# Performance work log

Hardware: AMD Instinct MI355X
Metric: run time of the kernel (lower is better)

## Reference

```python
import math
import jax, jax.numpy as jnp
from jax import lax
import numpy as np

D_MODEL = 1024
BATCH = 8
SEQ = 2048
DEPTH = 2

MOBA_HEADS = 8
HEAD_DIM = 64
MOBA_BLOCK = 256
MOBA_TOPK = 3
MOBA_Q_CHUNK = 16
MLA_HEADS = 8
MLA_Q_LORA = 384
MLA_KV_LORA = 256
MLA_NOPE = 64
MLA_ROPE = 32
MLA_V = 64
ROPE_THETA = 10000.0
DIFF_HEADS = 4
DIFF_QK = 64
DIFF_V = 2 * DIFF_QK
PLE_DIM = 256
Q_BLOCK = 128
NORM_EPS = 1e-5
NEG = -1e30

MOBA_W = MOBA_HEADS * HEAD_DIM
MLA_W = MLA_HEADS * MLA_V
DIFF_W = DIFF_HEADS * DIFF_V
DIFF_QK_W = DIFF_HEADS * 2 * DIFF_QK
IN_SIZES = (MOBA_W, MOBA_W, MOBA_W, MOBA_W,
            MLA_Q_LORA, MLA_KV_LORA, MLA_ROPE, MLA_W,
            DIFF_QK_W, DIFF_QK_W, DIFF_W, DIFF_W)
IN_WIDTH = sum(IN_SIZES)
N_BRANCH = 3
ALPHA = (2 * DEPTH) ** 0.25
BETA = (8 * DEPTH) ** -0.25


def _split_points():
    return [int(v) for v in np.cumsum(np.array(IN_SIZES))[:-1]]


def _alibi_slopes():
    n = MOBA_HEADS + DIFF_HEADS
    s = 2.0 ** (-8.0 * (np.arange(n) + 1) / n)
    diff_idx = np.arange(DIFF_HEADS) * (n // DIFF_HEADS)
    moba_idx = np.setdiff1d(np.arange(n), diff_idx)
    return (jnp.asarray(s[moba_idx], dtype=jnp.float32),
            jnp.asarray(s[diff_idx], dtype=jnp.float32))


def _rmsnorm(x, g, eps=1e-6):
    xf = x.astype(jnp.float32)
    y = xf * lax.rsqrt(jnp.mean(xf * xf, axis=-1, keepdims=True) + eps)
    return (y * g.astype(jnp.float32)).astype(x.dtype)


def _layernorm(x, g, b):
    xf = x.astype(jnp.float32)
    mu = jnp.mean(xf, axis=-1, keepdims=True)
    var = jnp.mean(jnp.square(xf - mu), axis=-1, keepdims=True)
    y = (xf - mu) * lax.rsqrt(var + NORM_EPS)
    return (y * g.astype(jnp.float32) + b.astype(jnp.float32)).astype(x.dtype)


def _rope(t, pos):
    d = t.shape[-1]
    freqs = ROPE_THETA ** (-jnp.arange(0, d, 2, dtype=jnp.float32) / d)
    ang = pos.astype(jnp.float32)[:, None] * freqs[None, :]
    cos, sin = jnp.cos(ang), jnp.sin(ang)
    tf = t.astype(jnp.float32)
    t1, t2 = tf[..., : d // 2], tf[..., d // 2:]
    return jnp.concatenate([t1 * cos - t2 * sin, t1 * sin + t2 * cos], axis=-1).astype(t.dtype)


def _split_heads(t, n):
    B, S, _ = t.shape
    return t.reshape(B, S, n, -1).transpose(0, 2, 1, 3)


def _merge_heads(t):
    B, H, S, d = t.shape
    return t.transpose(0, 2, 1, 3).reshape(B, S, H * d)


def moba_attention(q, k, v, slopes):
    B, H, S, dh = q.shape
    blk = MOBA_BLOCK
    nb = -(-S // blk)
    s_pad = nb * blk
    padw = ((0, 0), (0, 0), (0, s_pad - S), (0, 0))
    kp = jnp.pad(k, padw)
    vp = jnp.pad(v, padw)
    kb = kp.reshape(B, H, nb, blk, dh)
    vb = vp.reshape(B, H, nb, blk, dh)
    kmean = jnp.mean(kb.astype(jnp.float32), axis=3)
    pos = jnp.arange(S)
    gate = jnp.einsum('bhsd,bhnd->bhsn', q.astype(jnp.float32), kmean)
    past = jnp.arange(nb)[None, :] < (pos // blk)[:, None]
    gate = jnp.where(past, gate, -jnp.inf)
    kk = min(MOBA_TOPK, nb)
    _, sel = lax.top_k(gate, kk)

    C = MOBA_Q_CHUNK
    nc = S // C
    qc = q.reshape(B, H, nc, C, dh).transpose(2, 0, 1, 3, 4)
    selc = sel.reshape(B, H, nc, C, kk).transpose(2, 0, 1, 3, 4)
    bi = jnp.arange(B)[:, None, None, None]
    hi = jnp.arange(H)[None, :, None, None]
    scale = dh ** -0.5
    offs = jnp.arange(blk)

    def one(args):
        qi, si, c = args
        qpos = c * C + jnp.arange(C)
        ob = (c * C) // blk
        kg = kb[bi, hi, si]
        vg = vb[bi, hi, si]
        s_sel = jnp.einsum('bhqd,bhqjkd->bhqjk', qi, kg).astype(jnp.float32) * scale
        kpos_sel = si[..., None] * blk + offs
        dist_sel = (qpos[None, None, :, None, None] - kpos_sel).astype(jnp.float32)
        s_sel = s_sel - slopes[None, :, None, None, None] * dist_sel
        valid = jnp.arange(kk)[None, :] < (qpos // blk)[:, None]
        s_sel = jnp.where(valid[None, None, :, :, None], s_sel, NEG)
        ko = lax.dynamic_slice_in_dim(kp, ob * blk, blk, axis=2)
        vo = lax.dynamic_slice_in_dim(vp, ob * blk, blk, axis=2)
        dist_own = (qpos[:, None] - (ob * blk + offs)[None, :]).astype(jnp.float32)
        s_own = jnp.einsum('bhqd,bhkd->bhqk', qi, ko).astype(jnp.float32) * scale
        s_own = s_own - slopes[None, :, None, None] * dist_own
        s_own = jnp.where(dist_own >= 0, s_own, NEG)
        s_all = jnp.concatenate([s_sel.reshape(B, H, C, kk * blk), s_own], axis=-1)
        pr = jax.nn.softmax(s_all, axis=-1).astype(v.dtype)
        p_sel = pr[..., : kk * blk].reshape(B, H, C, kk, blk)
        p_own = pr[..., kk * blk:]
        return (jnp.einsum('bhqjk,bhqjkd->bhqd', p_sel, vg)
                + jnp.einsum('bhqk,bhkd->bhqd', p_own, vo))

    out = lax.map(one, (qc, selc, jnp.arange(nc)))
    return out.transpose(1, 2, 0, 3, 4).reshape(B, H, S, dh)


def mla_attention(q, k, v):
    B, H, S, dq = q.shape
    nq = S // Q_BLOCK
    scale = dq ** -0.5
    qb = q.reshape(B, H, nq, Q_BLOCK, dq).transpose(2, 0, 1, 3, 4)
    kpos = jnp.arange(S)

    def one(args):
        qi, i = args
        qpos = i * Q_BLOCK + jnp.arange(Q_BLOCK)
        s = jnp.einsum('bhqd,bhkd->bhqk', qi, k).astype(jnp.float32) * scale
        s = jnp.where(kpos[None, :] <= qpos[:, None], s, NEG)
        pr = jax.nn.softmax(s, axis=-1).astype(v.dtype)
        return jnp.einsum('bhqk,bhkd->bhqd', pr, v)

    out = lax.map(one, (qb, jnp.arange(nq)))
    return out.transpose(1, 2, 0, 3, 4).reshape(B, H, S, -1)


def diff_attention(q, k, v, slopes, lam):
    B, H, S = q.shape[:3]
    nq = S // Q_BLOCK
    scale = DIFF_QK ** -0.5
    qb = q.reshape(B, H, nq, Q_BLOCK, 2, DIFF_QK).transpose(2, 0, 1, 3, 4, 5)
    kpos = jnp.arange(S)

    def one(args):
        qi, i = args
        qpos = i * Q_BLOCK + jnp.arange(Q_BLOCK)
        dist = (qpos[:, None] - kpos[None, :]).astype(jnp.float32)
        s = jnp.einsum('bhqcd,bhkcd->bhcqk', qi, k).astype(jnp.float32) * scale
        s = s - slopes[None, :, None, None, None] * dist
        s = jnp.where(dist >= 0, s, NEG)
        pr = jax.nn.softmax(s, axis=-1)
        a = (pr[:, :, 0] - lam * pr[:, :, 1]).astype(v.dtype)
        return jnp.einsum('bhqk,bhkd->bhqd', a, v)

    out = lax.map(one, (qb, jnp.arange(nq)))
    return out.transpose(1, 2, 0, 3, 4).reshape(B, H, S, -1)


def _layer(x, p_i, li, w_in, gq, gkv, w_uq, w_ukv, lam_p, subln_g, w_a, w_b, w_c,
           w_m, b_m, w_o, ln_g, ln_b, w_pg, w_p, slopes_a, slopes_c):
    B, S, D = x.shape
    pos = jnp.arange(S)
    h = x @ w_in
    (a_q, a_k, a_v, a_z, b_cq, b_ckv, b_kr, b_z,
     c_q, c_k, c_v, c_z) = jnp.split(h, _split_points(), axis=-1)

    ya = moba_attention(_split_heads(a_q, MOBA_HEADS), _split_heads(a_k, MOBA_HEADS),
                        _split_heads(a_v, MOBA_HEADS), slopes_a)
    ya = _merge_heads(ya) * jax.nn.silu(a_z)

    cq = _rmsnorm(b_cq, gq)
    ckv = _rmsnorm(b_ckv, gkv)
    qh = _split_heads(cq @ w_uq, MLA_HEADS)
    q_b = jnp.concatenate([qh[..., :MLA_NOPE], _rope(qh[..., MLA_NOPE:], pos)], axis=-1)
    kvh = _split_heads(ckv @ w_ukv, MLA_HEADS)
    k_rope = _rope(b_kr[:, None], pos)
    k_b = jnp.concatenate([kvh[..., :MLA_NOPE],
                           jnp.broadcast_to(k_rope, (B, MLA_HEADS, S, MLA_ROPE))], axis=-1)
    yb = mla_attention(q_b, k_b, kvh[..., MLA_NOPE:])
    yb = _merge_heads(yb) * jax.nn.silu(b_z)

    lam_init = 0.8 - 0.6 * math.exp(-0.3 * li)
    lf = lam_p.astype(jnp.float32)
    lam = (jnp.exp(jnp.sum(lf[0] * lf[1])) - jnp.exp(jnp.sum(lf[2] * lf[3])) + lam_init)
    qc = c_q.reshape(B, S, DIFF_HEADS, 2, DIFF_QK).transpose(0, 2, 1, 3, 4)
    kc = c_k.reshape(B, S, DIFF_HEADS, 2, DIFF_QK).transpose(0, 2, 1, 3, 4)
    yc = diff_attention(qc, kc, _split_heads(c_v, DIFF_HEADS), slopes_c, lam)
    yc = _rmsnorm(yc, subln_g, eps=1e-5) * (1.0 - lam_init)
    yc = _merge_heads(yc) * jax.nn.silu(c_z)

    g = jax.nn.sigmoid(x @ w_m + b_m)
    ga, gb, gc = jnp.split(g, N_BRANCH, axis=-1)
    merged = ga * (ya @ w_a) + gb * (yb @ w_b) + gc * (yc @ w_c)
    out = merged @ w_o

    r = ALPHA * x + out
    r = r + jax.nn.sigmoid(r @ w_pg) * (p_i @ w_p)
    return _layernorm(r, ln_g, ln_b)


def setup_inputs(seed: int = 0) -> dict:
    key = jax.random.key(seed)
    ks = jax.random.split(key, 20)
    f32 = jnp.float32

    def nrm(k, shape, scale):
        return jax.random.normal(k, shape, f32) * scale

    L, D = DEPTH, D_MODEL
    return {
        'x': nrm(ks[0], (BATCH, SEQ, D), 1.0),
        'p': nrm(ks[1], (L, BATCH, SEQ, PLE_DIM), 1.0),
        'w_in': nrm(ks[2], (L, D, IN_WIDTH), D ** -0.5),
        'mla_q_norm_g': 1.0 + nrm(ks[3], (L, MLA_Q_LORA), 0.01),
        'mla_kv_norm_g': 1.0 + nrm(ks[4], (L, MLA_KV_LORA), 0.01),
        'mla_w_uq': nrm(ks[5], (L, MLA_Q_LORA, MLA_HEADS * (MLA_NOPE + MLA_ROPE)), MLA_Q_LORA ** -0.5),
        'mla_w_ukv': nrm(ks[6], (L, MLA_KV_LORA, MLA_HEADS * (MLA_NOPE + MLA_V)), MLA_KV_LORA ** -0.5),
        'diff_lambda': nrm(ks[7], (L, 4, DIFF_QK), 0.1),
        'diff_subln_g': 1.0 + nrm(ks[8], (L, DIFF_V), 0.01),
        'w_branch_a': nrm(ks[9], (L, MOBA_W, D), BETA * MOBA_W ** -0.5),
        'w_branch_b': nrm(ks[10], (L, MLA_W, D), BETA * MLA_W ** -0.5),
        'w_branch_c': nrm(ks[11], (L, DIFF_W, D), BETA * DIFF_W ** -0.5),
        'w_merge': nrm(ks[12], (L, D, N_BRANCH * D), D ** -0.5),
        'b_merge': nrm(ks[13], (L, N_BRANCH * D), 0.01),
        'w_out': nrm(ks[14], (L, D, D), BETA * D ** -0.5),
        'ln_g': 1.0 + nrm(ks[15], (L, D), 0.01),
        'ln_b': nrm(ks[16], (L, D), 0.01),
        'w_ple_gate': nrm(ks[17], (L, D, D), D ** -0.5),
        'w_ple': nrm(ks[18], (L, PLE_DIM, D), BETA * PLE_DIM ** -0.5),
    }


def reference(x, p, w_in, mla_q_norm_g, mla_kv_norm_g, mla_w_uq, mla_w_ukv, diff_lambda,
              diff_subln_g, w_branch_a, w_branch_b, w_branch_c, w_merge, b_merge, w_out,
              ln_g, ln_b, w_ple_gate, w_ple):
    slopes_a, slopes_c = _alibi_slopes()
    h = x
    for i in range(DEPTH):
        h = _layer(h, p[i], i, w_in[i], mla_q_norm_g[i], mla_kv_norm_g[i], mla_w_uq[i],
                   mla_w_ukv[i], diff_lambda[i], diff_subln_g[i], w_branch_a[i], w_branch_b[i],
                   w_branch_c[i], w_merge[i], b_merge[i], w_out[i], ln_g[i], ln_b[i],
                   w_ple_gate[i], w_ple[i], slopes_a, slopes_c)
    return h
```

## Files before the change

### kernel.hip

```cpp
#include <hip/hip_runtime.h>
#include <hip/hip_cooperative_groups.h>
#include <cstdio>
#include <cstdint>
namespace cg = cooperative_groups;
#ifndef REP_ATT
#define REP_ATT 1
#endif
#ifndef REP_P1
#define REP_P1 1
#endif
#ifndef REP_P0
#define REP_P0 1
#endif

#define LAS __attribute__((address_space(3)))
#define DI __device__ __forceinline__
typedef unsigned short bf16_t;
typedef short bf16x8 __attribute__((ext_vector_type(8)));
typedef short s16x4 __attribute__((ext_vector_type(4)));
typedef float f32x2 __attribute__((ext_vector_type(2)));
typedef float f32x4 __attribute__((ext_vector_type(4)));
typedef float f32x16 __attribute__((ext_vector_type(16)));
typedef unsigned u32x4 __attribute__((ext_vector_type(4)));
typedef unsigned u32x2 __attribute__((ext_vector_type(2)));
// ... 39 lines not shown

struct StaticOrder {
    int nM, nN, nwg, G, c;
    DI void init(int M_, int N_, int G_, int c_) { nM = M_ / BM; nN = N_ / BM; nwg = nM * nN; G = G_; c = c_; }
    DI bool next(int i, Unit& u) const {
        const long L = (long)i * G + c; if (L >= nwg) return false;
        int wgid = (int)L; { const int q = nwg / NXCD, r = nwg % NXCD, xcd = wgid % NXCD, off = wgid / NXCD; wgid = (xcd < r ? xcd * (q + 1) : r * (q + 1) + (xcd - r) * q) + off; }
        const int nig = WGM * nN, gid = wgid / nig, fm = gid * WGM, gsz = (nM - fm) < WGM ? (nM - fm) : WGM;
        u.pm = fm + ((wgid % nig) % gsz); u.pn = (wgid % nig) / gsz; return true;
    }
};
struct P1Order {
    int G, c;
    DI bool next(int i, Unit& u) const {
        const long L = (long)i * G + c; if (L >= 672) return false;
        if (L < 96) { u.pm = (int)L / 3; u.pn = 18 + (int)L % 3; return true; }
        const int nM = 32, nN = 18, nwg = 576;
        int wgid = (int)L - 96; { const int q = nwg / NXCD, r = nwg % NXCD, xcd = wgid % NXCD, off = wgid / NXCD; wgid = (xcd < r ? xcd * (q + 1) : r * (q + 1) + (xcd - r) * q) + off; }
        const int nig = WGM * nN, gid = wgid / nig, fm = gid * WGM, gsz = (nM - fm) < WGM ? (nM - fm) : WGM;
        u.pm = fm + ((wgid % nig) % gsz); u.pn = (wgid % nig) / gsz; return true;
    }
};
struct ListOrder {
    int lo, hi, nN, c, G;
    DI bool next(int i, Unit& u) const {
        int k0 = 0; if (c < lo) k0 = (lo - c + G - 1) / G;
        const int idx = c + (k0 + i) * G; if (idx >= hi) return false;
        const int loc = idx - lo; u.pm = loc / nN; u.pn = loc % nN; return true;
    }
};
struct MergeOrder {
    int c, G;
    DI bool next(int i, Unit& u) const {
        int tile = c + (i / 3) * G; const int br = i % 3; if (tile >= 256) return false;
        if (G == 256) tile = (c & 7) * 32 + (c >> 3);
        u.pm = br * 64 + (tile >> 2); u.pn = br * 4 + (tile & 3); return true;
    }
};

template <class Epi, class Sched>
DI void gemm_phase(LAS unsigned char* lds, const Gemm g, const Sched& S, const Epi& E) {
    const int tid = opaque_tid(), wid = __builtin_amdgcn_readfirstlane(tid >> 6), lane = tid & 63, wr = wid >> 2, wc = wid & 3, fr = lane & 15, fq = lane >> 4;
    const int K = g.K, nt = K / BK, lda = g.lda;
    unsigned voffA[2], voffB[2];
#pragma unroll
    for (int i = 0; i < 2; ++i) { int R, C; stage_rc(tid * 16 + i * 8192, R, C); const int Rb = (R & ~31) + perm32(R & 31);
        voffA[i] = (unsigned)(R * lda + C) * 2u; voffB[i] = (unsigned)(Rb * K + C) * 2u; }
    const size_t kstep = (size_t)(BK * 2);
    const size_t hstepA = (size_t)HALF * lda * 2, hstepB = (size_t)HALF * K * 2;
    const size_t tstepA = 2 * hstepA, tstepB = 2 * hstepB;
    const unsigned ldsw = (unsigned)wid * 1024u;
    const int aoff = lds_byte(wr * 64 + fr, fq * 8), boff = lds_byte(wc * 32 + fr, fq * 8);
#define PG8_SA(b, h) (((b) * 2 + (h)) * HTB)
#define PG8_SB(b, h) ((4 + (b) * 2 + (h)) * HTB)
#define PG8_STAGE(bufoff, gbase, voff) do { _Pragma("unroll") for (int _i = 0; _i < 2; ++_i) \
        __builtin_amdgcn_global_load_lds((const unsigned*)((const char*)(gbase) + (voff)[_i]), (LAS unsigned*)(lds + (bufoff) + ldsw + _i * 8192), 16, 0, 0); } while (0)
#define PG8_LDA(dst, b, h) do { _Pragma("unroll") for (int m = 0; m < 4; ++m) _Pragma("unroll") for (int k = 0; k < 2; ++k) dst[m][k] = *(const LAS bf16x8*)(lds + PG8_SA(b, h) + aoff + m * 2048 + k * 1024); } while (0)
#define PG8_LDB(dst, b, h) do { _Pragma("unroll") for (int n = 0; n < 2; ++n) _Pragma("unroll") for (int k = 0; k < 2; ++k) dst[n][k] = *(const LAS bf16x8*)(lds + PG8_SB(b, h) + boff + n * 2048 + k * 1024); } while (0)
#define PG8_MMA(ai, bj, At, Bt) do { __builtin_amdgcn_s_setprio(1); _Pragma("unroll") for (int m = 0; m < 4; ++m) _Pragma("unroll") for (int n = 0; n < 2; ++n) _Pragma("unroll") for (int k = 0; k < 2; ++k) \
        acc[ai][bj][m][n] = __builtin_amdgcn_mfma_f32_16x16x32_bf16(Bt[n][k], At[m][k], acc[ai][bj][m][n], 0, 0, 0); __builtin_amdgcn_s_setprio(0); } while (0)
#define PG8_WAIT_V(n) asm volatile("s_waitcnt vmcnt(" #n ")" ::: "memory")
#define PG8_WAIT_L(n) asm volatile("s_waitcnt lgkmcnt(" #n ")" ::: "memory")
#define PG8_BAR __builtin_amdgcn_s_barrier()
#define PG8_SCHED __builtin_amdgcn_sched_barrier(0)
    Unit cur, nxt; int ui = 0;
    if (!S.next(0, cur)) return;
    f32x4 acc[2][2][4][2];
#pragma unroll
    for (int a = 0; a < 2; ++a)
#pragma unroll
        for (int b = 0; b < 2; ++b)
#pragma unroll
            for (int m = 0; m < 4; ++m)
#pragma unroll
                for (int n = 0; n < 2; ++n) acc[a][b][m][n] = (f32x4){0.f, 0.f, 0.f, 0.f};
    bf16x8 At[4][2], B0[2][2], B1[2][2];
    const char* cA = (const char*)g.A + (size_t)cur.pm * tstepA; const char* cB = (const char*)g.Bt + (size_t)cur.pn * tstepB;
    PG8_STAGE(PG8_SB(0, 0), cB, voffB); PG8_STAGE(PG8_SB(0, 1), cB + hstepB, voffB); PG8_STAGE(PG8_SA(0, 0), cA, voffA); PG8_STAGE(PG8_SA(0, 1), cA + hstepA, voffA);
    if (wr == 1) PG8_BAR;
    PG8_WAIT_V(2); PG8_BAR;
    PG8_STAGE(PG8_SB(1, 0), cB + kstep, voffB); PG8_STAGE(PG8_SA(1, 0), cA + kstep, voffA); PG8_STAGE(PG8_SB(1, 1), cB + hstepB + kstep, voffB);
    PG8_WAIT_V(6); PG8_BAR;
    for (;;) {
        const bool has_next = S.next(ui + 1, nxt);
        const char* nA = has_next ? (const char*)g.A + (size_t)nxt.pm * tstepA : cA; const char* nB = has_next ? (const char*)g.Bt + (size_t)nxt.pn * tstepB : cB;
#pragma nounroll
        for (int t = 0; t < nt; t += 2) {
            const bool last = (t == nt - 2);
            const char* a1 = cA + (size_t)(t + 1) * kstep;
            const char* a2 = last ? nA : cA + (size_t)(t + 2) * kstep; const char* b2 = last ? nB : cB + (size_t)(t + 2) * kstep;
            const char* a3 = a2 + kstep; const char* b3 = b2 + kstep;
            PG8_LDB(B0, 0, 0); PG8_LDB(B1, 0, 1); PG8_SCHED; PG8_LDA(At, 0, 0); PG8_STAGE(PG8_SA(1, 1), a1 + hstepA, voffA);
            PG8_WAIT_V(8); PG8_WAIT_L(0); PG8_BAR; PG8_MMA(0, 0, At, B0); PG8_MMA(0, 1, At, B1); PG8_BAR; PG8_SCHED;
            PG8_LDA(At, 0, 1); PG8_STAGE(PG8_SB(0, 0), b2, voffB); PG8_STAGE(PG8_SB(0, 1), b2 + hstepB, voffB); PG8_STAGE(PG8_SA(0, 0), a2, voffA);
            PG8_WAIT_V(8); PG8_WAIT_L(0); PG8_BAR; PG8_MMA(1, 0, At, B0); PG8_MMA(1, 1, At, B1); PG8_BAR; PG8_SCHED;
            PG8_LDB(B0, 1, 0); PG8_LDB(B1, 1, 1); PG8_SCHED; PG8_LDA(At, 1, 0); PG8_STAGE(PG8_SA(0, 1), a2 + hstepA, voffA);
            PG8_WAIT_V(8); PG8_WAIT_L(0); PG8_BAR; PG8_MMA(0, 0, At, B0); PG8_MMA(0, 1, At, B1); PG8_BAR; PG8_SCHED;
            PG8_LDA(At, 1, 1); PG8_STAGE(PG8_SB(1, 0), b3, voffB); PG8_STAGE(PG8_SB(1, 1), b3 + hstepB, voffB); PG8_STAGE(PG8_SA(1, 0), a3, voffA);
            PG8_WAIT_V(8); PG8_WAIT_L(0); PG8_BAR; PG8_MMA(1, 0, At, B0); PG8_MMA(1, 1, At, B1); PG8_BAR; PG8_SCHED;
        }
        if (wr == 0) PG8_BAR;
        E(acc, cur, wr, wc, fr, fq);
        if (!has_next) break;
#pragma unroll
        for (int a = 0; a < 2; ++a)
#pragma unroll
            for (int b = 0; b < 2; ++b)
#pragma unroll
                for (int m = 0; m < 4; ++m)
#pragma unroll
                    for (int n = 0; n < 2; ++n) acc[a][b][m][n] = (f32x4){0.f, 0.f, 0.f, 0.f};
        cur = nxt; cA = nA; cB = nB; ++ui;
        if (wr == 1) PG8_BAR;
    }
    PG8_WAIT_V(0);
    PG8_BAR;
#undef PG8_SA
#undef PG8_SB
#undef PG8_STAGE
#undef PG8_LDA
// ... 88 lines not shown
                    sc = __builtin_amdgcn_rsqf(((a[0] + a[1]) + (a[2] + a[3]) + (b[0] + b[1]) + (b[2] + b[3])) * (1.f / 384.f) + 1e-6f) * QS96; }
                else { const f32x4 a = *(const f32x4*)(ST + (size_t)row * 4); sc = __builtin_amdgcn_rsqf(((a[0] + a[1]) + (a[2] + a[3])) * (1.f / 256.f) + 1e-6f); }
                const int pos = row & (SEQ - 1);
#pragma unroll
                for (int bj = 0; bj < 2; ++bj) { const int c0 = u.pn * BM + bj * HALF + wc * 32 + 8 * fq;
                    f32x4 v0 = acc[ai][bj][m][0] * sc, v1 = acc[ai][bj][m][1] * sc;
                    if (MODE == 0) { const int j = c0 % 96;
                        if (j >= 64) { const int i0 = (j - 64) >> 1; const f32x4 ca = *(const f32x4*)(rope + ((size_t)pos * 16 + i0) * 2), cb = *(const f32x4*)(rope + ((size_t)pos * 16 + i0 + 2) * 2);
                            v0 = (f32x4){v0[0] * ca[0] - v0[1] * ca[1], v0[0] * ca[1] + v0[1] * ca[0], v0[2] * ca[2] - v0[3] * ca[3], v0[2] * ca[3] + v0[3] * ca[2]};
                            v1 = (f32x4){v1[0] * cb[0] - v1[1] * cb[1], v1[0] * cb[1] + v1[1] * cb[0], v1[2] * cb[2] - v1[3] * cb[3], v1[2] * cb[3] + v1[3] * cb[2]}; }
                        *(u32x4*)(QB + ((size_t)((row >> 11) * 8 + c0 / 96) * SEQ + pos) * 96 + j) = pack8(v0, v1); }
                    else { if (c0 < 512) *(u32x4*)(KB + ((size_t)((row >> 11) * 8 + (c0 >> 6)) * SEQ + pos) * 96 + (c0 & 63)) = pack8(v0, v1);
                           else *(u32x4*)(VB + ((size_t)((row >> 11) * 8 + ((c0 - 512) >> 6)) * SEQ + pos) * 64 + (c0 & 63)) = pack8(v0, v1); }
                }
            }
    }
};
struct EpiG {
    bf16_t* G; const float* bias;
    DI void operator()(const Acc& acc, const Unit& u, int wr, int wc, int fr, int fq) const {
        const int row0 = u.pm * BM + wr * 64 + fr, col0 = u.pn * BM + wc * 32 + 8 * fq;
        f32x4 bv[2][2];
#pragma unroll
        for (int bj = 0; bj < 2; ++bj)
#pragma unroll
            for (int n = 0; n < 2; ++n) bv[bj][n] = *(const f32x4*)(bias + col0 + bj * HALF + 4 * n);
#pragma unroll
        for (int ai = 0; ai < 2; ++ai)
#pragma unroll
            for (int m = 0; m < 4; ++m) { bf16_t* rowp = G + (size_t)(row0 + ai * HALF + m * 16) * 3072 + col0;
#pragma unroll
                for (int bj = 0; bj < 2; ++bj) { f32x4 v0 = acc[ai][bj][m][0] + bv[bj][0], v1 = acc[ai][bj][m][1] + bv[bj][1];
#pragma unroll
                    for (int e = 0; e < 4; ++e) { v0[e] = sigm(v0[e]); v1[e] = sigm(v1[e]); }
                    *(u32x4*)(rowp + bj * HALF) = pack8(v0, v1); } }
    }
};
struct EpiMerge {
    const bf16_t* G; bf16_t* MG;
    DI void operator()(const Acc& acc, const Unit& u, int wr, int wc, int fr, int fq) const {
        const int br = u.pn >> 2, pm = u.pm - 64 * br, pn = u.pn & 3;
        const int row0 = pm * BM + wr * 64 + fr, col0 = pn * BM + wc * 32 + 8 * fq;
        const bf16_t* gp = G + (size_t)row0 * 3072 + br * 1024 + col0; bf16_t* mp = MG + (size_t)row0 * 1024 + col0;
#pragma unroll
        for (int ai = 0; ai < 2; ++ai) {
            u32x4 gq[8], pq[8];
#pragma unroll
            for (int m = 0; m < 4; ++m)
#pragma unroll
                for (int bj = 0; bj < 2; ++bj) { gq[m * 2 + bj] = *(const u32x4*)(gp + (size_t)(ai * HALF + m * 16) * 3072 + bj * HALF);
                    if (br > 0) pq[m * 2 + bj] = *(const u32x4*)(mp + (size_t)(ai * HALF + m * 16) * 1024 + bj * HALF); }
            __builtin_amdgcn_sched_barrier(0);
#pragma unroll
            for (int m = 0; m < 4; ++m)
#pragma unroll
                for (int bj = 0; bj < 2; ++bj) { f32x4 g0, g1; unpack8(gq[m * 2 + bj], g0, g1);
                    f32x4 v0 = acc[ai][bj][m][0] * g0, v1 = acc[ai][bj][m][1] * g1;
                    if (br > 0) { f32x4 p0, p1; unpack8(pq[m * 2 + bj], p0, p1); v0 += p0; v1 += p1; }
                    *(u32x4*)(mp + (size_t)(ai * HALF + m * 16) * 1024 + bj * HALF) = pack8(v0, v1); }
            __builtin_amdgcn_sched_barrier(0);
        }
    }
};
struct EpiR {
    const float* X; float* R; bf16_t* RB;
    DI void operator()(const Acc& acc, const Unit& u, int wr, int wc, int fr, int fq) const {
        const int row0 = u.pm * BM + wr * 64 + fr, col0 = u.pn * BM + wc * 32 + 8 * fq;
        const size_t base = (size_t)row0 * 1024 + col0;
#pragma unroll
        for (int hb = 0; hb < 4; ++hb) {
            const int ai = hb >> 1, m0 = (hb & 1) * 2;
            f32x4 xq[8];
#pragma unroll
            for (int mm = 0; mm < 2; ++mm)
#pragma unroll
                for (int bj = 0; bj < 2; ++bj) { const size_t off = base + (size_t)(ai * HALF + (m0 + mm) * 16) * 1024 + bj * HALF;
                    xq[(mm * 2 + bj) * 2] = *(const f32x4*)(X + off); xq[(mm * 2 + bj) * 2 + 1] = *(const f32x4*)(X + off + 4); }
            __builtin_amdgcn_sched_barrier(0);
#pragma unroll
            for (int mm = 0; mm < 2; ++mm)
#pragma unroll
                for (int bj = 0; bj < 2; ++bj) { const size_t off = base + (size_t)(ai * HALF + (m0 + mm) * 16) * 1024 + bj * HALF;
                    const f32x4 v0 = xq[(mm * 2 + bj) * 2] * ALPHA + acc[ai][bj][m0 + mm][0], v1 = xq[(mm * 2 + bj) * 2 + 1] * ALPHA + acc[ai][bj][m0 + mm][1];
                    *(f32x4*)(R + off) = v0; *(f32x4*)(R + off + 4) = v1;
                    *(u32x4*)(RB + off) = pack8(v0, v1); }
            __builtin_amdgcn_sched_barrier(0);
        }
    }
};
struct EpiBf {
    bf16_t* O;
    DI void operator()(const Acc& acc, const Unit& u, int wr, int wc, int fr, int fq) const {
// ... 297 lines not shown
            if (og + 1u == (tg + 1u) * nx) xb_add(&bar[XB_TOPGEN], 1u);
            else XB_SPIN(xb_ld(&bar[XB_TOPGEN]) == tg, bar);
            __builtin_amdgcn_fence(__ATOMIC_ACQUIRE, "agent");
            xb_add(&bar[XB_XGEN(x)], 1u);
            asm volatile("s_waitcnt vmcnt(0)" ::: "memory");
        } else {
            XB_SPIN(xb_ld(&bar[XB_XGEN(x)]) == gen, bar);
            __builtin_amdgcn_fence(__ATOMIC_ACQUIRE, "agent");
            asm volatile("s_waitcnt vmcnt(0)" ::: "memory");
        }
    }
    __syncthreads();
}

struct Params { const float* in[19]; float* out; unsigned char* ws; };

DI void colmap(int kind, int n, int& col, float& cs) {
    cs = 1.f;
    if (kind == 0) {
        if (n < 2048) { col = n; if (n < 512) cs = QS64; }
        else if (n < 2560) col = 2720 + (n - 2048);
        else if (n < 3072) { col = 3232 + (n - 2560); cs = QS64; }
        else if (n < 3584) col = 3744 + (n - 3072);
        else if (n < 4096) col = 4256 + (n - 3584);
        else if (n < 4608) col = 4768 + (n - 4096);
        else if (n < 4864) col = 2432 + (n - 4608);
        else if (n < 5248) col = 2048 + (n - 4864);
        else if (n < 5280) { const int j = n - 5248; col = 2688 + (j >> 1) + 16 * (j & 1); }
        else col = -1;
    } else if (kind == 1) col = n;
    else if (kind == 2) { const int h = n / 96, j = n % 96; if (j < 64) col = h * 96 + j; else { const int jj = j - 64; col = h * 96 + 64 + (jj >> 1) + 16 * (jj & 1); } }
    else { if (n < 512) col = (n >> 6) * 128 + (n & 63); else { const int m = n - 512; col = (m >> 6) * 128 + 64 + (m & 63); } }
}
DI void tr_tile(const float* src, int srcN, int K, bf16_t* dst, int kind, int n0, int k0, const float* kscale, LAS float* scr, int tid) {
    { const int nl = tid & 127, kl0 = tid >> 7; int col; float cs; colmap(kind, n0 + nl, col, cs);
      float v[16];
#pragma unroll
      for (int i = 0; i < 16; ++i) { const int kl = kl0 + 4 * i; v[i] = (col >= 0) ? src[(size_t)(k0 + kl) * srcN + col] : 0.f; }
#pragma unroll
      for (int i = 0; i < 16; ++i) { const int kl = kl0 + 4 * i; float w = v[i] * cs; if (kscale) w *= kscale[k0 + kl]; scr[kl * 129 + nl] = w; } }
    __syncthreads();
    { const int kp = tid & 31;
#pragma unroll
      for (int i = 0; i < 8; ++i) { const int nl = (tid >> 5) + 16 * i;
          *(unsigned*)(dst + (size_t)(n0 + nl) * K + k0 + 2 * kp) = pk2(scr[(2 * kp) * 129 + nl], scr[(2 * kp + 1) * 129 + nl]); } }
    __syncthreads();
}
typedef const __attribute__((address_space(4))) Params* KParams0;
DI void convert_weights(KParams0 Pk, int l, bf16_t* WT, LAS float* scr) {
    const int tid = opaque_tid();
    constexpr int T0 = 42 * 16, T1 = T0 + 24 * 16, T2 = T1 + 6 * 6, T3 = T2 + 8 * 4, T4 = T3 + 8 * 8, T5 = T4 + 8 * 8, T6 = T5 + 8 * 8, T7 = T6 + 8 * 16, T8 = T7 + 8 * 16, T9 = T8 + 8 * 4;
    for (int t = blockIdx.x; t < T9; t += gridDim.x) {
        const float* src; int srcN, K, kind, loc; bf16_t* dst; const float* ks = nullptr;
        if (t < T0) { src = Pk->in[2] + (size_t)l * 1024 * 5280; srcN = 5280; K = 1024; kind = 0; loc = t; dst = WT + OFF_WIN; }
        else if (t < T1) { src = Pk->in[12] + (size_t)l * 1024 * 3072; srcN = 3072; K = 1024; kind = 1; loc = t - T0; dst = WT + OFF_WIN + (size_t)5376 * 1024; }
        else if (t < T2) { src = Pk->in[5] + (size_t)l * 384 * 768; srcN = 768; K = 384; kind = 2; loc = t - T1; dst = WT + OFF_WUQ; ks = Pk->in[3] + l * 384; }
        else if (t < T3) { src = Pk->in[6] + (size_t)l * 256 * 1024; srcN = 1024; K = 256; kind = 3; loc = t - T2; dst = WT + OFF_WUKV; ks = Pk->in[4] + l * 256; }
        else if (t < T4) { src = Pk->in[9] + (size_t)l * 512 * 1024; srcN = 1024; K = 512; kind = 1; loc = t - T3; dst = WT + OFF_WABC; }
        else if (t < T5) { src = Pk->in[10] + (size_t)l * 512 * 1024; srcN = 1024; K = 512; kind = 1; loc = t - T4; dst = WT + OFF_WABC + (size_t)1024 * 512; }
        else if (t < T6) { src = Pk->in[11] + (size_t)l * 512 * 1024; srcN = 1024; K = 512; kind = 1; loc = t - T5; dst = WT + OFF_WABC + (size_t)2048 * 512; }
        else if (t < T7) { src = Pk->in[14] + (size_t)l * 1024 * 1024; srcN = 1024; K = 1024; kind = 1; loc = t - T6; dst = WT + OFF_WO; }
        else if (t < T8) { src = Pk->in[17] + (size_t)l * 1024 * 1024; srcN = 1024; K = 1024; kind = 1; loc = t - T7; dst = WT + OFF_WPG; }
        else { src = Pk->in[18] + (size_t)l * 256 * 1024; srcN = 1024; K = 256; kind = 1; loc = t - T8; dst = WT + OFF_WP; }
        const int kt = K / 64; const int n0 = (loc / kt) * 128, k0 = (loc % kt) * 64;
        tr_tile(src, srcN, K, dst, kind, n0, k0, ks, scr, tid);
    }
}
DI void convert_rows(const float* src, bf16_t* dst, size_t n) {
    const size_t stride = (size_t)gridDim.x * blockDim.x, ng = n / 8;
    for (size_t i = (size_t)blockIdx.x * blockDim.x + opaque_tid(); i < ng; i += 4 * stride) {
        f32x4 a[4], b[4];
#pragma unroll
        for (int j = 0; j < 4; ++j) { const size_t q = i + j * stride; if (q < ng) { a[j] = *(const f32x4*)(src + q * 8); b[j] = *(const f32x4*)(src + q * 8 + 4); } }
#pragma unroll
        for (int j = 0; j < 4; ++j) { const size_t q = i + j * stride; if (q < ng) *(u32x4*)(dst + q * 8) = pack8(a[j], b[j]); }
    }
}
typedef const __attribute__((address_space(4))) Params* KParams;
DI KParams kparams() { KParams p = (KParams)__builtin_amdgcn_kernarg_segment_ptr(); asm volatile("" : "+s"(p)); return p; }
DI unsigned char* wsbase() { unsigned char* w = kparams()->ws; asm volatile("" : "+s"(w)); return w; }

__global__ void __launch_bounds__(512, 2) fwd_megakernel(Params Punused) {
    extern __shared__ __attribute__((aligned(16))) unsigned char lds_raw[];
    cg::grid_group grid = cg::this_grid();
    LAS unsigned char* lds = (LAS unsigned char*)lds_raw;
#define G opaque_s((int)gridDim.x)
#define cu opaque_s((int)blockIdx.x)
#define XB_  ((bf16_t*)(ws + WS_XB))
#define WT_  ((bf16_t*)(ws + WS_WT))
#define PB_  ((bf16_t*)(ws + WS_PB))
#define Y_   ((bf16_t*)(ws + WS_Y))
#define H_   ((bf16_t*)(ws + WS_H))
#define QB_  ((bf16_t*)(ws + WS_MLA))
#define KB_  (QB_ + (size_t)HM * 768)
#define VB_  (KB_ + (size_t)HM * 768)
#define R_   ((float*)(ws + WS_H))
#define ROPE_ ((float*)(ws + CTL_ROPE))
#define KMP_ ((float*)(ws + CTL_KMP))
// ... 57 lines not shown
                    asm volatile("s_waitcnt vmcnt(0)" ::: "memory");
                }
                __syncthreads();
                { unsigned char* ws = wsbase();
                  pg8::Gemm g{H_ + C_CQL, WT_ + OFF_WUQ, HP, 384};
                  pg8::EpiUp<0> E{QB_, KB_, VB_, STQ_ + (size_t)hf * HM * 8, ROPE_}; pg8::gemm_phase(lds, g, Sq, E); }
                { unsigned char* ws = wsbase();
                  pg8::Gemm g{H_ + C_CKV, WT_ + OFF_WUKV, HP, 256};
                  pg8::EpiUp<1> E{QB_, KB_, VB_, STKV_ + (size_t)hf * HM * 4, ROPE_}; pg8::gemm_phase(lds, g, Skv, E); }
            }
            GSYNC();
            {
                for (int vcu = cu; vcu < 256; vcu += G)
                for (int step = 0; ; ++step) {
                    KParams P = kparams(); unsigned char* ws = P->ws;
                    const int x = vcu & 7, sl_ = vcu >> 3;
                    int type, u, bh;
                    if (step < 2) {
                        if (sl_ < 16) { type = 2; bh = 2 * x + (sl_ >> 3); const int j = sl_ & 7; u = (step == 0) ? 15 - j : j; }
                        else { const int t = sl_ - 16; bh = 4 * x + (t >> 2); type = step; u = 7 - (t & 3); }
                    } else {
                        if (opaque_tid() == 0) *(LAS int*)(lds + LDS_IDX) = (int)atomicAdd((unsigned*)(ws + WS_CTL) + 16 + (l * 2 + hf) * 8 + x, 1u);
                        __syncthreads();
                        const int k = *(LAS int*)(lds + LDS_IDX);
                        __syncthreads();
                        if (k >= 32) break;
                        u = 3 - (k >> 3); type = (k & 4) ? 0 : 1; bh = 4 * x + (k & 3);
                    }
                    if (type == 0) {
                        const int bl = bh >> 3, h = bh & 7, bg = 4 * hf + bl; const size_t ho = (size_t)bh * SEQ * 64;
                        const float sl = __builtin_amdgcn_exp2f(-(2.f / 3.f) * (float)(h + (h >> 1) + 2)) * LOG2E;
                        attn_unit<64, 64, 64, 256, true, true, true, 2>((LAS char*)lds, H_ + HM_AQ + ho, 64, H_ + HM_AK + ho, 64, H_ + HM_AV + ho, 64,
                            H_ + (size_t)bl * SEQ * HP + C_AZ + h * 64, HP,
                            Y_ + (size_t)bg * SEQ * 512 + h * 64, 512, u * 256, sl, KMP_ + (size_t)bg * 8 * 2 * 512 + h * 64, 0.f, nullptr, 1.f);
                    } else if (type == 1) {
                        const int bl = bh >> 3, h = bh & 7, bg = 4 * hf + bl;
                        attn_unit<96, 96, 64, 256, false, false, true, 2>((LAS char*)lds, QB_ + (size_t)bh * SEQ * 96, 96, KB_ + (size_t)bh * SEQ * 96, 96,
                            VB_ + (size_t)bh * SEQ * 64, 64, H_ + (size_t)bl * SEQ * HP + C_BZ + h * 64, HP,
                            Y_ + (size_t)M * 512 + (size_t)bg * SEQ * 512 + h * 64, 512, u * 256, 0.f, nullptr, 0.f, nullptr, 1.f);
                    } else {
                        const int bl = bh >> 2, h = bh & 3, bg = 4 * hf + bl; const size_t ho = (size_t)bh * SEQ * 128;
                        const float sl = __builtin_amdgcn_exp2f(-(2.f / 3.f) * (float)(3 * h + 1)) * LOG2E;
                        const float lam = ((const float*)(ws + CTL_LAM))[l];
                        const float post = (l == 0) ? 0.8f : (1.f - 0.35550906759096924f);
                        attn_unit<64, 128, 128, 128, true, false, false, 1>((LAS char*)lds, H_ + HM_CQ + ho, 128, H_ + HM_CK + ho, 128, H_ + HM_CV + ho, 128,
                            H_ + (size_t)bl * SEQ * HP + C_CZ + h * 128, HP,
                            Y_ + (size_t)2 * M * 512 + (size_t)bg * SEQ * 512 + h * 128, 512, u * 128, sl, nullptr, lam, P->in[8] + l * 128, post);
                    }
                }
            }
            GSYNC();
        }
        { KParams P = kparams(); unsigned char* ws = P->ws;
          pg8::Gemm g{XB_, WT_ + OFF_WIN + (size_t)5376 * 1024, D, D}; pg8::StaticOrder S; S.init(M, 3072, G, cu);
          pg8::EpiG E{H_, P->in[13] + l * 3072}; pg8::gemm_phase(lds, g, S, E); }
        GSYNC();
        { unsigned char* ws = wsbase();
          pg8::Gemm g{Y_, WT_ + OFF_WABC, 512, 512}; pg8::MergeOrder S{cu, G};
          pg8::EpiMerge E{H_, XB_}; pg8::gemm_phase(lds, g, S, E); }
        GSYNC();
        { KParams P = kparams(); unsigned char* ws = P->ws;
          pg8::Gemm g{XB_, WT_ + OFF_WO, D, D}; pg8::StaticOrder S; S.init(M, D, G, cu);
          pg8::EpiR E{(l == 0) ? P->in[0] : (const float*)P->out, R_, Y_}; pg8::gemm_phase(lds, g, S, E); }
        GSYNC();
        { unsigned char* ws = wsbase();
          pg8::Gemm g{PB_, WT_ + OFF_WP, 256, 256}; pg8::StaticOrder S; S.init(M, D, G, cu);
          pg8::EpiBf E{XB_}; pg8::gemm_phase(lds, g, S, E); }
        { unsigned char* ws = wsbase();
          pg8::Gemm g{Y_, WT_ + OFF_WPG, D, D}; pg8::StaticOrder S; S.init(M, D, G, cu);
          pg8::EpiR2 E{R_, XB_}; pg8::gemm_phase(lds, g, S, E); }
        GSYNC();
        {
            KParams P = kparams(); unsigned char* ws = P->ws;
            const int tid = opaque_tid(), lane = tid & 63, wid = tid >> 6;
            const float* lg = P->in[15] + l * 1024; const float* lb = P->in[16] + l * 1024;
            float* outp = P->out; const float* R = R_; bf16_t* XB = XB_;
            const int gstep = (int)gridDim.x * 8;
            for (int row = (int)blockIdx.x * 8 + wid; row < M; row += 2 * gstep) {
                const bool two = row + gstep < M;
                const float* rp0 = R + (size_t)row * 1024; const float* rp1 = R + (size_t)(two ? row + gstep : row) * 1024;
                f32x4 v[2][4]; float s0 = 0.f, s1 = 0.f;
#pragma unroll
                for (int j = 0; j < 4; ++j) { v[0][j] = *(const f32x4*)(rp0 + 4 * lane + 256 * j); v[1][j] = *(const f32x4*)(rp1 + 4 * lane + 256 * j); }
#pragma unroll
                for (int j = 0; j < 4; ++j) { s0 += (v[0][j][0] + v[0][j][1]) + (v[0][j][2] + v[0][j][3]); s1 += (v[1][j][0] + v[1][j][1]) + (v[1][j][2] + v[1][j][3]); }
#pragma unroll
                for (int k = 1; k < 64; k <<= 1) { s0 += __shfl_xor(s0, k); s1 += __shfl_xor(s1, k); }
                const float mu0 = s0 * (1.f / 1024.f), mu1 = s1 * (1.f / 1024.f); float q0 = 0.f, q1 = 0.f;
#pragma unroll
                for (int j = 0; j < 4; ++j) { v[0][j] -= mu0; v[1][j] -= mu1;
                    q0 += (v[0][j][0] * v[0][j][0] + v[0][j][1] * v[0][j][1]) + (v[0][j][2] * v[0][j][2] + v[0][j][3] * v[0][j][3]);
                    q1 += (v[1][j][0] * v[1][j][0] + v[1][j][1] * v[1][j][1]) + (v[1][j][2] * v[1][j][2] + v[1][j][3] * v[1][j][3]); }
// ... 45 lines not shown
```

Measured before the change: 1.741 ms.

## Fuse three branch merge GEMMs into one K-concatenated GEMM with in-loop gate rescaling

The three branch projections were separate GEMMs over K=512, each reading back the merged partial sum in its epilogue. They now run as one GEMM over K=1536: branch outputs are written interleaved into one 1536-wide buffer and the weights are transposed into a matching concatenated layout. At the K-boundaries a hook rescales the accumulator by the ratio of consecutive branch gates, so only the last gate is applied in the epilogue. This removes the read-modify-write passes over the merged output, with extra division, gates clamped away from zero, and some precision loss from the rescaling.

```diff
diff --git a/kernel.hip b/kernel.hip
--- a/kernel.hip
+++ b/kernel.hip
@@ -95,14 +95,15 @@
 struct MergeOrder {
     int c, G;
     DI bool next(int i, Unit& u) const {
-        int tile = c + (i / 3) * G; const int br = i % 3; if (tile >= 256) return false;
+        int tile = c + i * G; if (tile >= 256) return false;
         if (G == 256) tile = (c & 7) * 32 + (c >> 3);
-        u.pm = br * 64 + (tile >> 2); u.pn = br * 4 + (tile & 3); return true;
-    }
-};
-
-template <class Epi, class Sched>
-DI void gemm_phase(LAS unsigned char* lds, const Gemm g, const Sched& S, const Epi& E) {
+        u.pm = tile >> 2; u.pn = tile & 3; return true;
+    }
+};
+
+struct NoHook { static constexpr bool ACTIVE = false; template <class A> DI void operator()(A&, const Unit&, int, int, int, int, int) const {} };
+template <class Epi, class Sched, class Hook = NoHook>
+DI void gemm_phase(LAS unsigned char* lds, const Gemm g, const Sched& S, const Epi& E, const Hook& HK = Hook()) {
     const int tid = opaque_tid(), wid = __builtin_amdgcn_readfirstlane(tid >> 6), lane = tid & 63, wr = wid >> 2, wc = wid & 3, fr = lane & 15, fq = lane >> 4;
     const int K = g.K, nt = K / BK, lda = g.lda;
     unsigned voffA[2], voffB[2];
@@ -149,6 +150,7 @@
         const char* nA = has_next ? (const char*)g.A + (size_t)nxt.pm * tstepA : cA; const char* nB = has_next ? (const char*)g.Bt + (size_t)nxt.pn * tstepB : cB;
 #pragma nounroll
         for (int t = 0; t < nt; t += 2) {
+            if (Hook::ACTIVE) { if (t == 8 || t == 16) { HK(acc, cur, t, wr, wc, fr, fq); asm volatile("s_waitcnt vmcnt(0)" ::: "memory"); } }
             const bool last = (t == nt - 2);
             const char* a1 = cA + (size_t)(t + 1) * kstep;
             const char* a2 = last ? nA : cA + (size_t)(t + 2) * kstep; const char* b2 = last ? nB : cB + (size_t)(t + 2) * kstep;
@@ -303,32 +305,53 @@
 #pragma unroll
                 for (int bj = 0; bj < 2; ++bj) { f32x4 v0 = acc[ai][bj][m][0] + bv[bj][0], v1 = acc[ai][bj][m][1] + bv[bj][1];
 #pragma unroll
-                    for (int e = 0; e < 4; ++e) { v0[e] = sigm(v0[e]); v1[e] = sigm(v1[e]); }
+                    for (int e = 0; e < 4; ++e) { v0[e] = fmaxf(sigm(v0[e]), 1e-12f); v1[e] = fmaxf(sigm(v1[e]), 1e-12f); }
                     *(u32x4*)(rowp + bj * HALF) = pack8(v0, v1); } }
+    }
+};
+struct MergeHook {
+    static constexpr bool ACTIVE = true;
+    const bf16_t* G;
+    DI void operator()(Acc& acc, const Unit& u, int t, int wr, int wc, int fr, int fq) const {
+        const int seg = (t == 8) ? 0 : 1;
+        const int row0 = u.pm * BM + wr * 64 + fr, col0 = u.pn * BM + wc * 32 + 8 * fq;
+        const bf16_t* gp = G + (size_t)row0 * 3072 + seg * 1024 + col0;
+#pragma unroll
+        for (int ai = 0; ai < 2; ++ai) {
+            u32x4 ga[8], gb[8];
+#pragma unroll
+            for (int m = 0; m < 4; ++m)
+#pragma unroll
+                for (int bj = 0; bj < 2; ++bj) { const bf16_t* p = gp + (size_t)(ai * HALF + m * 16) * 3072 + bj * HALF; ga[m * 2 + bj] = *(const u32x4*)p; gb[m * 2 + bj] = *(const u32x4*)(p + 1024); }
+            __builtin_amdgcn_sched_barrier(0);
+#pragma unroll
+            for (int m = 0; m < 4; ++m)
+#pragma unroll
+                for (int bj = 0; bj < 2; ++bj) { f32x4 a0, a1, b0, b1; unpack8(ga[m * 2 + bj], a0, a1); unpack8(gb[m * 2 + bj], b0, b1);
+#pragma unroll
+                    for (int e = 0; e < 4; ++e) { acc[ai][bj][m][0][e] *= a0[e] * __builtin_amdgcn_rcpf(b0[e]); acc[ai][bj][m][1][e] *= a1[e] * __builtin_amdgcn_rcpf(b1[e]); } }
+            __builtin_amdgcn_sched_barrier(0);
+        }
     }
 };
 struct EpiMerge {
     const bf16_t* G; bf16_t* MG;
     DI void operator()(const Acc& acc, const Unit& u, int wr, int wc, int fr, int fq) const {
-        const int br = u.pn >> 2, pm = u.pm - 64 * br, pn = u.pn & 3;
-        const int row0 = pm * BM + wr * 64 + fr, col0 = pn * BM + wc * 32 + 8 * fq;
-        const bf16_t* gp = G + (size_t)row0 * 3072 + br * 1024 + col0; bf16_t* mp = MG + (size_t)row0 * 1024 + col0;
+        const int row0 = u.pm * BM + wr * 64 + fr, col0 = u.pn * BM + wc * 32 + 8 * fq;
+        const bf16_t* gp = G + (size_t)row0 * 3072 + 2048 + col0; bf16_t* mp = MG + (size_t)row0 * 1024 + col0;
 #pragma unroll
         for (int ai = 0; ai < 2; ++ai) {
-            u32x4 gq[8], pq[8];
+            u32x4 gq[8];
 #pragma unroll
             for (int m = 0; m < 4; ++m)
 #pragma unroll
-                for (int bj = 0; bj < 2; ++bj) { gq[m * 2 + bj] = *(const u32x4*)(gp + (size_t)(ai * HALF + m * 16) * 3072 + bj * HALF);
-                    if (br > 0) pq[m * 2 + bj] = *(const u32x4*)(mp + (size_t)(ai * HALF + m * 16) * 1024 + bj * HALF); }
+                for (int bj = 0; bj < 2; ++bj) gq[m * 2 + bj] = *(const u32x4*)(gp + (size_t)(ai * HALF + m * 16) * 3072 + bj * HALF);
             __builtin_amdgcn_sched_barrier(0);
 #pragma unroll
             for (int m = 0; m < 4; ++m)
 #pragma unroll
                 for (int bj = 0; bj < 2; ++bj) { f32x4 g0, g1; unpack8(gq[m * 2 + bj], g0, g1);
-                    f32x4 v0 = acc[ai][bj][m][0] * g0, v1 = acc[ai][bj][m][1] * g1;
-                    if (br > 0) { f32x4 p0, p1; unpack8(pq[m * 2 + bj], p0, p1); v0 += p0; v1 += p1; }
-                    *(u32x4*)(mp + (size_t)(ai * HALF + m * 16) * 1024 + bj * HALF) = pack8(v0, v1); }
+                    *(u32x4*)(mp + (size_t)(ai * HALF + m * 16) * 1024 + bj * HALF) = pack8(acc[ai][bj][m][0] * g0, acc[ai][bj][m][1] * g1); }
             __builtin_amdgcn_sched_barrier(0);
         }
     }
@@ -692,7 +715,7 @@
     else if (kind == 2) { const int h = n / 96, j = n % 96; if (j < 64) col = h * 96 + j; else { const int jj = j - 64; col = h * 96 + 64 + (jj >> 1) + 16 * (jj & 1); } }
     else { if (n < 512) col = (n >> 6) * 128 + (n & 63); else { const int m = n - 512; col = (m >> 6) * 128 + 64 + (m & 63); } }
 }
-DI void tr_tile(const float* src, int srcN, int K, bf16_t* dst, int kind, int n0, int k0, const float* kscale, LAS float* scr, int tid) {
+DI void tr_tile(const float* src, int srcN, int ldd, bf16_t* dst, int kind, int n0, int k0, const float* kscale, LAS float* scr, int tid) {
     { const int nl = tid & 127, kl0 = tid >> 7; int col; float cs; colmap(kind, n0 + nl, col, cs);
       float v[16];
 #pragma unroll
@@ -703,7 +726,7 @@
     { const int kp = tid & 31;
 #pragma unroll
       for (int i = 0; i < 8; ++i) { const int nl = (tid >> 5) + 16 * i;
-          *(unsigned*)(dst + (size_t)(n0 + nl) * K + k0 + 2 * kp) = pk2(scr[(2 * kp) * 129 + nl], scr[(2 * kp + 1) * 129 + nl]); } }
+          *(unsigned*)(dst + (size_t)(n0 + nl) * ldd + k0 + 2 * kp) = pk2(scr[(2 * kp) * 129 + nl], scr[(2 * kp + 1) * 129 + nl]); } }
     __syncthreads();
 }
 typedef const __attribute__((address_space(4))) Params* KParams0;
@@ -711,19 +734,19 @@
     const int tid = opaque_tid();
     constexpr int T0 = 42 * 16, T1 = T0 + 24 * 16, T2 = T1 + 6 * 6, T3 = T2 + 8 * 4, T4 = T3 + 8 * 8, T5 = T4 + 8 * 8, T6 = T5 + 8 * 8, T7 = T6 + 8 * 16, T8 = T7 + 8 * 16, T9 = T8 + 8 * 4;
     for (int t = blockIdx.x; t < T9; t += gridDim.x) {
-        const float* src; int srcN, K, kind, loc; bf16_t* dst; const float* ks = nullptr;
+        const float* src; int srcN, K, kind, loc, ldd = 0; bf16_t* dst; const float* ks = nullptr;
         if (t < T0) { src = Pk->in[2] + (size_t)l * 1024 * 5280; srcN = 5280; K = 1024; kind = 0; loc = t; dst = WT + OFF_WIN; }
         else if (t < T1) { src = Pk->in[12] + (size_t)l * 1024 * 3072; srcN = 3072; K = 1024; kind = 1; loc = t - T0; dst = WT + OFF_WIN + (size_t)5376 * 1024; }
         else if (t < T2) { src = Pk->in[5] + (size_t)l * 384 * 768; srcN = 768; K = 384; kind = 2; loc = t - T1; dst = WT + OFF_WUQ; ks = Pk->in[3] + l * 384; }
         else if (t < T3) { src = Pk->in[6] + (size_t)l * 256 * 1024; srcN = 1024; K = 256; kind = 3; loc = t - T2; dst = WT + OFF_WUKV; ks = Pk->in[4] + l * 256; }
-        else if (t < T4) { src = Pk->in[9] + (size_t)l * 512 * 1024; srcN = 1024; K = 512; kind = 1; loc = t - T3; dst = WT + OFF_WABC; }
-        else if (t < T5) { src = Pk->in[10] + (size_t)l * 512 * 1024; srcN = 1024; K = 512; kind = 1; loc = t - T4; dst = WT + OFF_WABC + (size_t)1024 * 512; }
-        else if (t < T6) { src = Pk->in[11] + (size_t)l * 512 * 1024; srcN = 1024; K = 512; kind = 1; loc = t - T5; dst = WT + OFF_WABC + (size_t)2048 * 512; }
+        else if (t < T4) { src = Pk->in[9] + (size_t)l * 512 * 1024; srcN = 1024; K = 512; kind = 1; loc = t - T3; dst = WT + OFF_WABC; ldd = 1536; }
+        else if (t < T5) { src = Pk->in[10] + (size_t)l * 512 * 1024; srcN = 1024; K = 512; kind = 1; loc = t - T4; dst = WT + OFF_WABC + 512; ldd = 1536; }
+        else if (t < T6) { src = Pk->in[11] + (size_t)l * 512 * 1024; srcN = 1024; K = 512; kind = 1; loc = t - T5; dst = WT + OFF_WABC + 1024; ldd = 1536; }
         else if (t < T7) { src = Pk->in[14] + (size_t)l * 1024 * 1024; srcN = 1024; K = 1024; kind = 1; loc = t - T6; dst = WT + OFF_WO; }
         else if (t < T8) { src = Pk->in[17] + (size_t)l * 1024 * 1024; srcN = 1024; K = 1024; kind = 1; loc = t - T7; dst = WT + OFF_WPG; }
         else { src = Pk->in[18] + (size_t)l * 256 * 1024; srcN = 1024; K = 256; kind = 1; loc = t - T8; dst = WT + OFF_WP; }
         const int kt = K / 64; const int n0 = (loc / kt) * 128, k0 = (loc % kt) * 64;
-        tr_tile(src, srcN, K, dst, kind, n0, k0, ks, scr, tid);
+        tr_tile(src, srcN, ldd ? ldd : K, dst, kind, n0, k0, ks, scr, tid);
     }
 }
 DI void convert_rows(const float* src, bf16_t* dst, size_t n) {
@@ -847,12 +870,12 @@
                         const float sl = __builtin_amdgcn_exp2f(-(2.f / 3.f) * (float)(h + (h >> 1) + 2)) * LOG2E;
                         attn_unit<64, 64, 64, 256, true, true, true, 2>((LAS char*)lds, H_ + HM_AQ + ho, 64, H_ + HM_AK + ho, 64, H_ + HM_AV + ho, 64,
                             H_ + (size_t)bl * SEQ * HP + C_AZ + h * 64, HP,
-                            Y_ + (size_t)bg * SEQ * 512 + h * 64, 512, u * 256, sl, KMP_ + (size_t)bg * 8 * 2 * 512 + h * 64, 0.f, nullptr, 1.f);
+                            Y_ + (size_t)bg * SEQ * 1536 + h * 64, 1536, u * 256, sl, KMP_ + (size_t)bg * 8 * 2 * 512 + h * 64, 0.f, nullptr, 1.f);
                     } else if (type == 1) {
                         const int bl = bh >> 3, h = bh & 7, bg = 4 * hf + bl;
                         attn_unit<96, 96, 64, 256, false, false, true, 2>((LAS char*)lds, QB_ + (size_t)bh * SEQ * 96, 96, KB_ + (size_t)bh * SEQ * 96, 96,
                             VB_ + (size_t)bh * SEQ * 64, 64, H_ + (size_t)bl * SEQ * HP + C_BZ + h * 64, HP,
-                            Y_ + (size_t)M * 512 + (size_t)bg * SEQ * 512 + h * 64, 512, u * 256, 0.f, nullptr, 0.f, nullptr, 1.f);
+                            Y_ + 512 + (size_t)bg * SEQ * 1536 + h * 64, 1536, u * 256, 0.f, nullptr, 0.f, nullptr, 1.f);
                     } else {
                         const int bl = bh >> 2, h = bh & 3, bg = 4 * hf + bl; const size_t ho = (size_t)bh * SEQ * 128;
                         const float sl = __builtin_amdgcn_exp2f(-(2.f / 3.f) * (float)(3 * h + 1)) * LOG2E;
@@ -860,7 +883,7 @@
                         const float post = (l == 0) ? 0.8f : (1.f - 0.35550906759096924f);
                         attn_unit<64, 128, 128, 128, true, false, false, 1>((LAS char*)lds, H_ + HM_CQ + ho, 128, H_ + HM_CK + ho, 128, H_ + HM_CV + ho, 128,
                             H_ + (size_t)bl * SEQ * HP + C_CZ + h * 128, HP,
-                            Y_ + (size_t)2 * M * 512 + (size_t)bg * SEQ * 512 + h * 128, 512, u * 128, sl, nullptr, lam, P->in[8] + l * 128, post);
+                            Y_ + 1024 + (size_t)bg * SEQ * 1536 + h * 128, 1536, u * 128, sl, nullptr, lam, P->in[8] + l * 128, post);
                     }
                 }
             }
@@ -871,8 +894,8 @@
           pg8::EpiG E{H_, P->in[13] + l * 3072}; pg8::gemm_phase(lds, g, S, E); }
         GSYNC();
         { unsigned char* ws = wsbase();
-          pg8::Gemm g{Y_, WT_ + OFF_WABC, 512, 512}; pg8::MergeOrder S{cu, G};
-          pg8::EpiMerge E{H_, XB_}; pg8::gemm_phase(lds, g, S, E); }
+          pg8::Gemm g{Y_, WT_ + OFF_WABC, 1536, 1536}; pg8::MergeOrder S{cu, G};
+          pg8::EpiMerge E{H_, XB_}; pg8::MergeHook HK{H_}; pg8::gemm_phase(lds, g, S, E, HK); }
         GSYNC();
         { KParams P = kparams(); unsigned char* ws = P->ws;
           pg8::Gemm g{XB_, WT_ + OFF_WO, D, D}; pg8::StaticOrder S; S.init(M, D, G, cu);
```

New measurement: 1.735 ms. Within noise of the previous version (-0.3%).
